# Optimization experiments

Measured on AMD Instinct MI355X. Metric: run time of the kernel, lower is better.

Reference implementation:

```python
"""Hybrid bidirectional encoder trunk, two layers, applied to two request groups with shared weights.

Layer i uses token mixer (i mod 2): 0 = windowed grouped-query attention (+-128 tokens, ALiBi, per-head sink logit),
1 = 2-D neighbourhood attention over a GRID_W-wide token grid with a learned 2-D relative position bias.
In every layer 4 memory cross-attention heads run in parallel with the mixer heads (one combined input
projection, one output projection). Each layer is followed by a gated ConvFFN. Pre-RMSNorm, plain residuals,
final RMSNorm.

Inputs : x_prompt (BATCH, SEQ, D_MODEL), x_sample (DEC_BATCH, DEC_SEQ, D_MODEL),
         mem_prompt (BATCH, MEM_LEN, D_MODEL), mem_sample (DEC_BATCH, MEM_LEN, D_MODEL), weights.
Outputs: (y_prompt (BATCH, SEQ, D_MODEL), y_sample (DEC_BATCH, DEC_SEQ, D_MODEL)).
"""
import jax, jax.numpy as jnp
from jax import lax
import numpy as np

D_MODEL = 1024
BATCH = 32
SEQ = 2048
DEPTH = 2
DEC_BATCH = 1
DEC_SEQ = 16384

HEAD_DIM = 64
N_Q_HEADS = 12
N_KV_HEADS_A = 4
N_MEM_HEADS = 4
MEM_LEN = 256
WINDOW = 128
BLOCK = 128
GRID_W = 64
NA_ROWS_MAX = 8
NA_COLS = 16
D_FF = 2816
CONV_W = 3
EPS = 1e-6
NEG = -1e30
N_LAYERS_A = (DEPTH + 1) // 2
N_LAYERS_B = DEPTH // 2
Q_WIDTH = N_Q_HEADS * HEAD_DIM
KV_WIDTH_A = N_KV_HEADS_A * HEAD_DIM
MEM_WIDTH = N_MEM_HEADS * HEAD_DIM
IN_WIDTH_A = Q_WIDTH + 2 * KV_WIDTH_A + MEM_WIDTH
IN_WIDTH_B = 3 * Q_WIDTH + MEM_WIDTH
MIX_WIDTH = Q_WIDTH + MEM_WIDTH
RPB_ROWS = 2 * NA_ROWS_MAX - 1
RPB_COLS = 2 * NA_COLS - 1


def rms_norm(x, g):
    xf = x.astype(jnp.float32)
    y = xf * lax.rsqrt(jnp.mean(xf * xf, axis=-1, keepdims=True) + EPS)
    return (y * g.astype(jnp.float32)).astype(x.dtype)


def alibi_slopes(n):
    return jnp.asarray((2.0 ** (-8.0 * np.arange(1, n + 1, dtype=np.float32) / n)).astype(np.float32))


def window_gqa(q, k, v, sink):
    """q (B,T,Hq,d), k/v (B,T,Hkv,d), sink (Hq,) -> (B,T,Hq*d). Each query sees |t-s| <= WINDOW."""
    B, T, Hq, d = q.shape
    Hkv = k.shape[2]
    rep = Hq // Hkv
    nb = T // BLOCK
    kb_len = BLOCK + 2 * WINDOW
    kp = jnp.pad(k, ((0, 0), (WINDOW, WINDOW), (0, 0), (0, 0)))
    vp = jnp.pad(v, ((0, 0), (WINDOW, WINDOW), (0, 0), (0, 0)))
    qg = q.reshape(B, T, Hkv, rep, d)
    rel = jnp.arange(BLOCK)[:, None] - jnp.arange(kb_len)[None, :] + WINDOW
    in_window = jnp.abs(rel) <= WINDOW
    alibi = -alibi_slopes(Hq).reshape(Hkv, rep, 1, 1) * jnp.abs(rel).astype(jnp.float32)
    sink_f = sink.astype(jnp.float32).reshape(Hkv, rep, 1)
    scale = HEAD_DIM ** -0.5

    def one_block(j):
        start = j * BLOCK
        qb = lax.dynamic_slice_in_dim(qg, start, BLOCK, axis=1).astype(jnp.float32)
        kb = lax.dynamic_slice_in_dim(kp, start, kb_len, axis=1).astype(jnp.float32)
        vb = lax.dynamic_slice_in_dim(vp, start, kb_len, axis=1).astype(jnp.float32)
        s_pos = start - WINDOW + jnp.arange(kb_len)
        valid = in_window & ((s_pos >= 0) & (s_pos < T))[None, :]
        sc = jnp.einsum('bqgrd,bkgd->bgrqk', qb, kb) * scale + alibi
        sc = jnp.where(valid, sc, NEG)
        m = jnp.maximum(sc.max(axis=-1), sink_f)
        p = jnp.exp(sc - m[..., None])
        denom = p.sum(axis=-1) + jnp.exp(sink_f - m)
        o = jnp.einsum('bgrqk,bkgd->bqgrd', p, vb)
        o = o / jnp.transpose(denom, (0, 3, 1, 2))[..., None]
        return o.astype(q.dtype)

    out = lax.map(one_block, jnp.arange(nb))
    return jnp.moveaxis(out, 0, 1).reshape(B, T, Hq * d)


def neighbourhood_attn(q, k, v, rpb):
    """q/k/v (B,T,H,d), rpb (H,RPB_ROWS,RPB_COLS) -> (B,T,H*d). Token t sits at (t//GRID_W, t%GRID_W)."""
    B, T, H, d = q.shape
    rows = T // GRID_W
    kr = min(NA_ROWS_MAX, rows)
    qg = q.reshape(B, rows, GRID_W, H, d)
    kg = k.reshape(B, rows, GRID_W, H, d)
    vg = v.reshape(B, rows, GRID_W, H, d)
    cols = np.arange(GRID_W)
    c0 = np.clip(cols - NA_COLS // 2, 0, GRID_W - NA_COLS)
    col_idx = c0[:, None] + np.arange(NA_COLS)[None, :]
    dc = col_idx - cols[:, None]
    bias_cols = rpb.astype(jnp.float32)[:, :, dc + NA_COLS - 1]
    scale = HEAD_DIM ** -0.5

    def one_row(r):
        r0 = jnp.clip(r - kr // 2, 0, rows - kr)
        qr = lax.dynamic_index_in_dim(qg, r, axis=1, keepdims=False).astype(jnp.float32)
        kw = lax.dynamic_slice_in_dim(kg, r0, kr, axis=1)
        vw = lax.dynamic_slice_in_dim(vg, r0, kr, axis=1)
        kq = kw[:, :, col_idx].astype(jnp.float32)
        vq = vw[:, :, col_idx].astype(jnp.float32)
        dr = r0 + jnp.arange(kr) - r + NA_ROWS_MAX - 1
        bias = jnp.transpose(bias_cols[:, dr], (0, 2, 1, 3))
        sc = jnp.einsum('bchd,bicjhd->bhcij', qr, kq) * scale + bias[None]
        p = jax.nn.softmax(sc.reshape(B, H, GRID_W, kr * NA_COLS), axis=-1)
        p = p.reshape(B, H, GRID_W, kr, NA_COLS)
        o = jnp.einsum('bhcij,bicjhd->bchd', p, vq)
        return o.astype(q.dtype)

    out = lax.map(one_row, jnp.arange(rows))
    return jnp.moveaxis(out, 0, 1).reshape(B, T, H * d)


def memory_attn(qm, mem_n, w_mem_kv):
    """qm (B,T,Hm,d), mem_n (B,MEM_LEN,D) -> (B,T,Hm*d). Dense attention over the memory tokens."""
    B, T, Hm, d = qm.shape
    kv = mem_n @ w_mem_kv
    km, vm = jnp.split(kv, 2, axis=-1)
    km = km.reshape(B, -1, Hm, d).astype(jnp.float32)
    vm = vm.reshape(B, -1, Hm, d).astype(jnp.float32)
    sc = jnp.einsum('bthd,bmhd->bhtm', qm.astype(jnp.float32), km) * (HEAD_DIM ** -0.5)
    p = jax.nn.softmax(sc, axis=-1)
    o = jnp.einsum('bhtm,bmhd->bthd', p, vm)
    return o.reshape(B, T, Hm * d).astype(qm.dtype)


def conv_ffn(h, w_gate, w_up, conv_w, conv_b, w_down):
    """Gated MLP with a centred depthwise convolution (width CONV_W) on the gate branch before SiLU."""
    T = h.shape[1]
    g = h @ w_gate
    pad = CONV_W // 2
    gp = jnp.pad(g, ((0, 0), (pad, pad), (0, 0)))
    g = sum(gp[:, tap:tap + T] * conv_w[tap] for tap in range(CONV_W)) + conv_b
    return (jax.nn.silu(g) * (h @ w_up)) @ w_down


def trunk(x, mem, g_mix, g_mem, w_in_a, sink_a, w_in_b, rpb_b, w_mem_kv, w_o,
          g_ffn, w_gate, w_up, conv_w, conv_b, w_down, g_final):
    B, T, _ = x.shape
    for i in range(DEPTH):
        h = rms_norm(x, g_mix[i])
        mem_n = rms_norm(mem, g_mem[i])
        j = i // 2
        if i % 2 == 0:
            proj = h @ w_in_a[j]
            q, k, v, qm = jnp.split(proj, [Q_WIDTH, Q_WIDTH + KV_WIDTH_A, Q_WIDTH + 2 * KV_WIDTH_A], axis=-1)
            o_mix = window_gqa(q.reshape(B, T, N_Q_HEADS, HEAD_DIM),
                               k.reshape(B, T, N_KV_HEADS_A, HEAD_DIM),
                               v.reshape(B, T, N_KV_HEADS_A, HEAD_DIM), sink_a[j])
        else:
            proj = h @ w_in_b[j]
            q, k, v, qm = jnp.split(proj, [Q_WIDTH, 2 * Q_WIDTH, 3 * Q_WIDTH], axis=-1)
            o_mix = neighbourhood_attn(q.reshape(B, T, N_Q_HEADS, HEAD_DIM),
                                       k.reshape(B, T, N_Q_HEADS, HEAD_DIM),
                                       v.reshape(B, T, N_Q_HEADS, HEAD_DIM), rpb_b[j])
        o_mem = memory_attn(qm.reshape(B, T, N_MEM_HEADS, HEAD_DIM), mem_n, w_mem_kv[i])
        x = x + jnp.concatenate([o_mix, o_mem], axis=-1) @ w_o[i]
        h = rms_norm(x, g_ffn[i])
        x = x + conv_ffn(h, w_gate[i], w_up[i], conv_w[i], conv_b[i], w_down[i])
    return rms_norm(x, g_final)


def setup_inputs(seed: int = 0) -> dict:
    key = jax.random.key(seed)
    ks = jax.random.split(key, 20)
    f32 = jnp.float32

    def nrm(k, shape, scale):
        return jax.random.normal(k, shape, f32) * scale

    return {
        "x_prompt": nrm(ks[0], (BATCH, SEQ, D_MODEL), 1.0),
        "x_sample": nrm(ks[1], (DEC_BATCH, DEC_SEQ, D_MODEL), 1.0),
        "mem_prompt": nrm(ks[2], (BATCH, MEM_LEN, D_MODEL), 1.0),
        "mem_sample": nrm(ks[3], (DEC_BATCH, MEM_LEN, D_MODEL), 1.0),
        "g_mix": 1.0 + nrm(ks[4], (DEPTH, D_MODEL), 0.02),
        "g_mem": 1.0 + nrm(ks[5], (DEPTH, D_MODEL), 0.02),
        "w_in_a": nrm(ks[6], (N_LAYERS_A, D_MODEL, IN_WIDTH_A), D_MODEL ** -0.5),
        "sink_a": nrm(ks[7], (N_LAYERS_A, N_Q_HEADS), 0.5),
        "w_in_b": nrm(ks[8], (N_LAYERS_B, D_MODEL, IN_WIDTH_B), D_MODEL ** -0.5),
        "rpb_b": nrm(ks[9], (N_LAYERS_B, N_Q_HEADS, RPB_ROWS, RPB_COLS), 0.1),
        "w_mem_kv": nrm(ks[10], (DEPTH, D_MODEL, 2 * MEM_WIDTH), D_MODEL ** -0.5),
        "w_o": nrm(ks[11], (DEPTH, MIX_WIDTH, D_MODEL), MIX_WIDTH ** -0.5),
        "g_ffn": 1.0 + nrm(ks[12], (DEPTH, D_MODEL), 0.02),
        "w_gate": nrm(ks[13], (DEPTH, D_MODEL, D_FF), D_MODEL ** -0.5),
        "w_up": nrm(ks[14], (DEPTH, D_MODEL, D_FF), D_MODEL ** -0.5),
        "conv_w": nrm(ks[15], (DEPTH, CONV_W, D_FF), CONV_W ** -0.5),
        "conv_b": nrm(ks[16], (DEPTH, D_FF), 0.01),
        "w_down": nrm(ks[17], (DEPTH, D_FF, D_MODEL), D_FF ** -0.5),
        "g_final": 1.0 + nrm(ks[18], (D_MODEL,), 0.02),
    }


def reference(x_prompt, x_sample, mem_prompt, mem_sample, g_mix, g_mem, w_in_a, sink_a, w_in_b, rpb_b,
              w_mem_kv, w_o, g_ffn, w_gate, w_up, conv_w, conv_b, w_down, g_final):
    y_prompt = trunk(x_prompt, mem_prompt, g_mix, g_mem, w_in_a, sink_a, w_in_b, rpb_b, w_mem_kv, w_o,
                     g_ffn, w_gate, w_up, conv_w, conv_b, w_down, g_final)
    y_sample = trunk(x_sample, mem_sample, g_mix, g_mem, w_in_a, sink_a, w_in_b, rpb_b, w_mem_kv, w_o,
                     g_ffn, w_gate, w_up, conv_w, conv_b, w_down, g_final)
    return (y_prompt, y_sample)
```

## Files before the change

kernel.hip:

```cpp
#include <hip/hip_runtime.h>
#include <hip/hip_cooperative_groups.h>
#include <cstdio>
#include <cstdint>
namespace cg = cooperative_groups;

#ifndef PROBE_REP
#define PROBE_REP 0
#endif
#define NREP(k) (((PROBE_REP >> (k)) & 1) ? 2 : 1)
#ifndef MK_ONE_LAUNCH
#define MK_ONE_LAUNCH 1
#endif

namespace pg8 {
#define PG8_LAS __attribute__((address_space(3)))
typedef unsigned short bf16_t;
typedef short bf16x8 __attribute__((ext_vector_type(8)));
typedef float f32x4 __attribute__((ext_vector_type(4)));
typedef unsigned u32x4 __attribute__((ext_vector_type(4)));
typedef unsigned u32x2 __attribute__((ext_vector_type(2)));
constexpr int BM = 256, BK = 64, HALF = 128, HTB = HALF * BK * 2, STAGE_BYTES = 8 * HTB, NXCD = 8, WGM = 8;

__host__ __device__ __forceinline__ int lds_byte(int r, int c) { const int st = (r >> 4) * 2 + (c >> 5), rr = r & 15, cc = c & 31, ob = rr * 64 + cc * 2; return st * 1024 + (ob ^ (((ob >> 9) & 1) << 5)); }
__host__ __device__ __forceinline__ void stage_rc(int b, int& R, int& C) { const int st = b / 1024, sb = b % 1024, swz = sb ^ (((sb >> 9) & 1) << 5); R = (st >> 1) * 16 + swz / 64; C = (st & 1) * 32 + (swz % 64) / 2; }
// ... 12 lines not shown
        const int nig = WGM * nN, gid = wgid / nig, fm = gid * WGM, gsz = (nM - fm) < WGM ? (nM - fm) : WGM;
        u.pm = fm + ((wgid % nig) % gsz); u.pn = (wgid % nig) / gsz; return true;
    }
};

__device__ __forceinline__ unsigned cvt_pk_bf16(float lo, float hi) { unsigned r; asm volatile("v_cvt_pk_bf16_f32 %0, %1, %2" : "=v"(r) : "v"(lo), "v"(hi)); return r; }
__device__ __forceinline__ float rstd_of(const float* ss, int row) { const f32x4 p = *(const f32x4*)(ss + (size_t)row * 4); return __builtin_amdgcn_rsqf(((p[0] + p[1]) + (p[2] + p[3])) * (1.0f / 1024.0f) + 1e-6f); }


__device__ __forceinline__ u32x4 xchg8(const u32x4 v) {
    u32x4 r;
#pragma unroll
    for (int i = 0; i < 4; ++i) r[i] = (unsigned)__builtin_amdgcn_update_dpp(0, (int)v[i], 0x128, 0xf, 0xf, true);
    return r;
}
__device__ __forceinline__ u32x4 sel4(bool c, const u32x4 a, const u32x4 b) { u32x4 r; r.x = c ? a.x : b.x; r.y = c ? a.y : b.y; r.z = c ? a.z : b.z; r.w = c ? a.w : b.w; return r; }

struct EpiScaleBf16 {
    static constexpr bool PERM = true;
    bf16_t* O; int ldc; const float* ss;
    __device__ __forceinline__ void operator()(f32x4 (&acc)[2][2][4][2], const Unit& u, int wr, int wc, int fr, int fq) const {
        asm volatile("" : "+v"(fr), "+v"(fq)); asm volatile("" : "+s"(wr), "+s"(wc));
        const bool lo = fr < 8;
        const int row0 = u.pm * BM + wr * 64 + fr, col0 = u.pn * BM + wc * 64 + 8 * fq;
        bf16_t* base = O + (size_t)(u.pm * BM + wr * 64 + (fr & 7)) * ldc + col0 + (lo ? 0 : 32);
#pragma unroll
        for (int ai = 0; ai < 2; ++ai)
#pragma unroll
            for (int m = 0; m < 4; ++m) {
                const float rs = rstd_of(ss, row0 + ai * HALF + m * 16);
                u32x4 w[2];
#pragma unroll
                for (int bj = 0; bj < 2; ++bj) { const f32x4 v0 = acc[ai][bj][m][0] * rs, v1 = acc[ai][bj][m][1] * rs;
                    w[bj].x = cvt_pk_bf16(v0[0], v0[1]); w[bj].y = cvt_pk_bf16(v0[2], v0[3]); w[bj].z = cvt_pk_bf16(v1[0], v1[1]); w[bj].w = cvt_pk_bf16(v1[2], v1[3]); }
                const u32x4 y = xchg8(sel4(lo, w[1], w[0]));
                bf16_t* rp = base + (size_t)(ai * HALF + m * 16) * ldc;
                *(u32x4*)rp = sel4(lo, w[0], y);
                *(u32x4*)(rp + (size_t)8 * ldc) = sel4(lo, y, w[1]);
            }
    }
};

__device__ __forceinline__ f32x4 bf_lo4(unsigned w0, unsigned w1) { return (f32x4){__builtin_bit_cast(float, w0 << 16), __builtin_bit_cast(float, w0 & 0xffff0000u), __builtin_bit_cast(float, w1 << 16), __builtin_bit_cast(float, w1 & 0xffff0000u)}; }
struct EpiResid {
    static constexpr bool PERM = true;
    bf16_t* xb; float* ss; PG8_LAS float* red;
    __device__ __forceinline__ void operator()(f32x4 (&acc)[2][2][4][2], const Unit& u, int wr, int wc, int fr, int fq) const {
        asm volatile("" : "+v"(fr), "+v"(fq)); asm volatile("" : "+s"(wr), "+s"(wc));
        const bool lo = fr < 8;
        const int col0 = u.pn * BM + wc * 64 + 8 * fq;
        bf16_t* base = xb + (size_t)(u.pm * BM + wr * 64 + (fr & 7)) * 1024 + col0 + (lo ? 0 : 32);
#pragma unroll
        for (int ai = 0; ai < 2; ++ai)
#pragma unroll
            for (int m = 0; m < 4; ++m) {
                const int rl = ai * HALF + wr * 64 + m * 16 + fr;
                bf16_t* rp = base + (size_t)(ai * HALF + m * 16) * 1024;
                const u32x4 la = *(const u32x4*)rp, lb = *(const u32x4*)(rp + (size_t)8 * 1024);
                const u32x4 yi = xchg8(sel4(lo, lb, la));
                u32x4 xo[2]; xo[0] = sel4(lo, la, yi); xo[1] = sel4(lo, yi, lb);
                float sq = 0.f; u32x4 w[2];
#pragma unroll
                for (int bj = 0; bj < 2; ++bj) {
                    const f32x4 v0 = acc[ai][bj][m][0] + bf_lo4(xo[bj].x, xo[bj].y), v1 = acc[ai][bj][m][1] + bf_lo4(xo[bj].z, xo[bj].w);
                    sq += (v0[0] * v0[0] + v0[1] * v0[1]) + (v0[2] * v0[2] + v0[3] * v0[3]) + (v1[0] * v1[0] + v1[1] * v1[1]) + (v1[2] * v1[2] + v1[3] * v1[3]);
                    w[bj].x = cvt_pk_bf16(v0[0], v0[1]); w[bj].y = cvt_pk_bf16(v0[2], v0[3]); w[bj].z = cvt_pk_bf16(v1[0], v1[1]); w[bj].w = cvt_pk_bf16(v1[2], v1[3]);
                }
                const u32x4 yo = xchg8(sel4(lo, w[1], w[0]));
                *(u32x4*)rp = sel4(lo, w[0], yo); *(u32x4*)(rp + (size_t)8 * 1024) = sel4(lo, yo, w[1]);
                sq += __shfl_xor(sq, 16); sq += __shfl_xor(sq, 32);
                if (fq == 0) red[rl * 4 + wc] = sq;
            }
        asm volatile("s_waitcnt lgkmcnt(0)" ::: "memory"); __builtin_amdgcn_s_barrier(); asm volatile("" ::: "memory");
        const int tid = threadIdx.x;
        if (tid < 256) { const f32x4 p = *(const PG8_LAS f32x4*)(red + tid * 4); ss[(size_t)(u.pm * BM + tid) * 4 + u.pn] = (p[0] + p[1]) + (p[2] + p[3]); }
    }
};

struct EpiFinal {
    static constexpr bool PERM = true;
    const bf16_t* xb; float* xout; const float* gfin; float* xs; unsigned* cnt; PG8_LAS float* red;
    __device__ __forceinline__ void operator()(f32x4 (&acc)[2][2][4][2], const Unit& u, int wr, int wc, int fr, int fq) const {
        asm volatile("" : "+v"(fr), "+v"(fq)); asm volatile("" : "+s"(wr), "+s"(wc));
        const int col0 = u.pn * BM + wc * 64 + 8 * fq;
#pragma unroll
        for (int ai = 0; ai < 2; ++ai)
#pragma unroll
            for (int m = 0; m < 4; ++m) {
                const int rl = ai * HALF + wr * 64 + m * 16 + fr, row = u.pm * BM + rl;
                const bf16_t* xi = xb + (size_t)row * 1024 + col0;
                float sq = 0.f;
#pragma unroll
                for (int bj = 0; bj < 2; ++bj) {
                    const u32x4 xo = *(const u32x4*)(xi + bj * 32);
                    const f32x4 v0 = acc[ai][bj][m][0] + bf_lo4(xo.x, xo.y), v1 = acc[ai][bj][m][1] + bf_lo4(xo.z, xo.w);
                    sq += (v0[0] * v0[0] + v0[1] * v0[1]) + (v0[2] * v0[2] + v0[3] * v0[3]) + (v1[0] * v1[0] + v1[1] * v1[1]) + (v1[2] * v1[2] + v1[3] * v1[3]);
                    acc[ai][bj][m][0] = v0; acc[ai][bj][m][1] = v1;
                }
                sq += __shfl_xor(sq, 16); sq += __shfl_xor(sq, 32);
                if (fq == 0) red[rl * 4 + wc] = sq;
            }
        asm volatile("s_waitcnt lgkmcnt(0)" ::: "memory"); __builtin_amdgcn_s_barrier(); asm volatile("" ::: "memory");
        const int tid = threadIdx.x;
        unsigned* cw_ = cnt + 64 * u.pm;
        if (tid < 256) {
            const f32x4 p = *(const PG8_LAS f32x4*)(red + tid * 4);
            __hip_atomic_store(xs + (size_t)(u.pm * 4 + u.pn) * 256 + tid, (p[0] + p[1]) + (p[2] + p[3]), __ATOMIC_RELAXED, __HIP_MEMORY_SCOPE_AGENT);
            asm volatile("s_waitcnt vmcnt(0)" ::: "memory");
            if ((tid & 63) == 0) __hip_atomic_fetch_add(cw_, 1u, __ATOMIC_RELAXED, __HIP_MEMORY_SCOPE_AGENT);
        }
        if (tid < 64) {
            unsigned sp = 0u;
            while ((unsigned)__builtin_amdgcn_readfirstlane(__hip_atomic_load(cw_, __ATOMIC_RELAXED, __HIP_MEMORY_SCOPE_AGENT)) < 16u) { __builtin_amdgcn_s_sleep(2); if (++sp > (1u << 24)) break; }
            __builtin_amdgcn_fence(__ATOMIC_ACQUIRE, "agent");
        }
        asm volatile("s_waitcnt vmcnt(0) lgkmcnt(0)" ::: "memory"); __builtin_amdgcn_s_barrier(); asm volatile("" ::: "memory");
        if (tid < 256) {
            const float* xp = xs + (size_t)(u.pm * 4) * 256 + tid;
            const float t0 = __hip_atomic_load(xp, __ATOMIC_RELAXED, __HIP_MEMORY_SCOPE_AGENT), t1 = __hip_atomic_load(xp + 256, __ATOMIC_RELAXED, __HIP_MEMORY_SCOPE_AGENT),
                        t2 = __hip_atomic_load(xp + 512, __ATOMIC_RELAXED, __HIP_MEMORY_SCOPE_AGENT), t3 = __hip_atomic_load(xp + 768, __ATOMIC_RELAXED, __HIP_MEMORY_SCOPE_AGENT);
            red[1024 + tid] = __builtin_amdgcn_rsqf(((t0 + t1) + (t2 + t3)) * (1.0f / 1024.0f) + 1e-6f);
        }
        asm volatile("s_waitcnt lgkmcnt(0)" ::: "memory"); __builtin_amdgcn_s_barrier(); asm volatile("" ::: "memory");
        f32x4 gv[2][2];
#pragma unroll
        for (int bj = 0; bj < 2; ++bj) { gv[bj][0] = *(const f32x4*)(gfin + col0 + bj * 32); gv[bj][1] = *(const f32x4*)(gfin + col0 + bj * 32 + 4); }
#pragma unroll
        for (int ai = 0; ai < 2; ++ai)
#pragma unroll
            for (int m = 0; m < 4; ++m) {
                const int rl = ai * HALF + wr * 64 + m * 16 + fr, row = u.pm * BM + rl;
                const float rs = red[1024 + rl];
                float* xo = xout + (size_t)row * 1024 + col0;
#pragma unroll
                for (int bj = 0; bj < 2; ++bj) { *(f32x4*)(xo + bj * 32) = acc[ai][bj][m][0] * rs * gv[bj][0]; *(f32x4*)(xo + bj * 32 + 4) = acc[ai][bj][m][1] * rs * gv[bj][1]; }
            }
    }
};

struct EpiGateUp {
    static constexpr bool PERM = true;
    bf16_t* act; const float* ss; const float* cw; const float* cb; float* sb; PG8_LAS float* edge;
    __device__ __forceinline__ void operator()(f32x4 (&acc)[2][2][4][2], const Unit& u, int wr, int wc, int fr, int fq) const {
        asm volatile("" : "+v"(fr), "+v"(fq)); asm volatile("" : "+s"(wr), "+s"(wc));
        const int slot0 = wc * 32 + 8 * fq, fcol0 = u.pn * 128 + slot0;
#pragma unroll
        for (int ai = 0; ai < 2; ++ai)
#pragma unroll
            for (int m = 0; m < 4; ++m) {
                const float rs = rstd_of(ss, u.pm * BM + ai * HALF + wr * 64 + m * 16 + fr);
#pragma unroll
                for (int bj = 0; bj < 2; ++bj)
#pragma unroll
                    for (int n = 0; n < 2; ++n) acc[ai][bj][m][n] = acc[ai][bj][m][n] * rs;
            }
        PG8_LAS float* eB = edge + slot0, * eT = edge + 17 * 128 + slot0;
        if (fr == 0 || fr == 15) {
            PG8_LAS float* e0 = (fr == 15 ? eB + 128 : eT) + wr * 4 * 128;
#pragma unroll
            for (int ai = 0; ai < 2; ++ai)
#pragma unroll
                for (int m = 0; m < 4; ++m) { *(PG8_LAS f32x4*)(e0 + (ai * 8 + m) * 128) = acc[ai][0][m][0]; *(PG8_LAS f32x4*)(e0 + (ai * 8 + m) * 128 + 4) = acc[ai][0][m][1]; }
        }
        asm volatile("s_waitcnt lgkmcnt(0)" ::: "memory"); __builtin_amdgcn_s_barrier(); asm volatile("" ::: "memory");
        const PG8_LAS float* rB = eB + wr * 4 * 128, * rT = eT + (wr * 4 + 1) * 128;
        const int rowb = u.pm * BM + wr * 64 + fr;
        u32x2 keep[2][4];
#pragma unroll
        for (int n = 0; n < 2; ++n) {
            const f32x4 w0 = *(const f32x4*)(cw + fcol0 + 4 * n), w1 = *(const f32x4*)(cw + 2816 + fcol0 + 4 * n), w2 = *(const f32x4*)(cw + 5632 + fcol0 + 4 * n), bb = *(const f32x4*)(cb + fcol0 + 4 * n);
#pragma unroll
            for (int ai = 0; ai < 2; ++ai)
#pragma unroll
                for (int m = 0; m < 4; ++m) {
                    const f32x4 ep = *(const PG8_LAS f32x4*)(rB + (ai * 8 + m) * 128 + 4 * n), en = *(const PG8_LAS f32x4*)(rT + (ai * 8 + m) * 128 + 4 * n);
                    f32x4 cv, av;
#pragma unroll
                    for (int e = 0; e < 4; ++e) {
                        const float g = acc[ai][0][m][n][e];
                        const float up = __builtin_bit_cast(float, __builtin_amdgcn_update_dpp(0, __builtin_bit_cast(int, g), 0x111, 0xf, 0xf, true));
                        const float dn = __builtin_bit_cast(float, __builtin_amdgcn_update_dpp(0, __builtin_bit_cast(int, g), 0x101, 0xf, 0xf, true));
                        const float prev = (fr == 0) ? ep[e] : up, next = (fr == 15) ? en[e] : dn;
                        const float c = w0[e] * prev + w1[e] * g + w2[e] * next + bb[e];
                        const float sg = __builtin_amdgcn_rcpf(1.0f + __builtin_amdgcn_exp2f(-1.4426950408889634f * c));
                        cv[e] = c; av[e] = c * sg * acc[ai][1][m][n][e];
                    }
                    const bool seam = (ai == 0 && m == 0) ? (wr == 0 && fr == 0) : ((ai == 1 && m == 3) ? (wr == 1 && fr == 15) : false);
                    if (seam) {
                        float* s = sb + (size_t)((u.pm * 2 + ai) * 3) * 2816 + fcol0 + 4 * n;
                        *(f32x4*)(s) = acc[ai][0][m][n]; *(f32x4*)(s + 2816) = cv; *(f32x4*)(s + 5632) = acc[ai][1][m][n];
                    }
                    {
                        u32x2 w; w.x = cvt_pk_bf16(av[0], av[1]); w.y = cvt_pk_bf16(av[2], av[3]);
                        if (n == 0) keep[ai][m] = w;
                        else if (!seam) { u32x4 w4; w4.x = keep[ai][m].x; w4.y = keep[ai][m].y; w4.z = w.x; w4.w = w.y; *(u32x4*)(act + ilv_off(rowb + ai * HALF + m * 16, fcol0, 2816)) = w4; }
                    }
                }
        }
    }
};

template <class Epi, class Sched, bool ALIGN_EPI = true, bool SP2 = true>
__device__ __forceinline__ void gemm_phase(PG8_LAS unsigned char* lds, const Gemm g, const Sched& S, const Epi& E) {
    int tid = threadIdx.x; asm volatile("" : "+v"(tid));
    const int wid = __builtin_amdgcn_readfirstlane(tid >> 6), lane = tid & 63, wr = wid >> 2, wc = wid & 3, fr = lane & 15, fq = lane >> 4;
    const int K = g.K, nt = K / BK;
    unsigned voffA[2], voffB[2];
#pragma unroll
    for (int i = 0; i < 2; ++i) { int R, C; stage_rc(tid * 16 + i * 8192, R, C); const int Rb = Epi::PERM ? (64 * (R >> 5) + perm32(R & 31)) : R;
        voffA[i] = g.ailv ? (unsigned)ilv_off(R, C, K) * 2u : (unsigned)(R * K + C) * 2u; voffB[i] = (unsigned)(Rb * K + C) * 2u; }
    const size_t kstep = (size_t)(BK * 2), kstepA = g.ailv ? 2 * kstep : kstep;
    const size_t hstepA = (size_t)HALF * K * 2, hstepB = (size_t)32 * K * 2;
    const size_t tstep = 2 * hstepA;
    const unsigned ldsw = (unsigned)wid * 1024u;
    const int aoff = lds_byte(wr * 64 + fr, fq * 8), boff = lds_byte(wc * 32 + fr, fq * 8);
#define PG8_SA(b, h) (((b) * 2 + (h)) * HTB)
#define PG8_SB(b, h) ((4 + (b) * 2 + (h)) * HTB)
#define PG8_STAGE(bufoff, gbase, voff) do { _Pragma("unroll") for (int _i = 0; _i < 2; ++_i) \
// ... 265 lines not shown
}
template <int UN> __device__ __forceinline__ void kt_store(const KRegs<UN>& R, LAS unsigned char* kt, int kl_lo, int kl_hi) {
    const int total = (kl_hi - kl_lo) * 8;
#pragma unroll
    for (int uu = 0; uu < UN; ++uu) {
        const int idx = threadIdx.x + uu * NWAVES * 64;
        if (idx < total) { const int kl = kl_lo + (idx >> 3), c = idx & 7; *(LAS u32x4*)(kt + kl * 128 + ((c ^ ((kl >> 1) & 7)) << 4)) = R.a[uu]; }
    }
}
__device__ __forceinline__ void load_kfrag_lds(bf16x8 (&f)[4], const LAS unsigned char* kt, int kl  , int hi) {
    const LAS unsigned char* p = kt + kl * 128; const int sw = (kl >> 1) & 7;
#pragma unroll
    for (int ks = 0; ks < 4; ++ks) f[ks] = *(const LAS bf16x8*)(p + (((2 * ks + hi) ^ sw) << 4));
}
__device__ __forceinline__ void load_frag4(bf16x8 (&f)[4], const bf16* p) {
#pragma unroll
    for (int ks = 0; ks < 4; ++ks) f[ks] = *(const bf16x8*)(p + 16 * ks);
}
__device__ __forceinline__ void attn_step(f32x16& s, float& m, float& l, f32x16 (&o)[2], const LAS unsigned char* vt, int VSb, int kb0, int lane) {
    float mxa = fmaxf(fmaxf(s[0], s[1]), s[2]), mxb = fmaxf(fmaxf(s[3], s[4]), s[5]);
    mxa = fmaxf(fmaxf(mxa, s[6]), s[7]); mxb = fmaxf(fmaxf(mxb, s[8]), s[9]); mxa = fmaxf(fmaxf(mxa, s[10]), s[11]); mxb = fmaxf(fmaxf(mxb, s[12]), s[13]); mxa = fmaxf(fmaxf(mxa, s[14]), s[15]);
    float mx = fmaxf(mxa, mxb);
    mx = fmaxf(mx, __shfl_xor(mx, 32));
    if (__any(mx > m + 8.0f)) {
        const float mn = fmaxf(m, mx);
        const float corr = __builtin_amdgcn_exp2f(m - mn);
        m = mn; l = l * corr;
#pragma unroll
        for (int d = 0; d < 2; ++d) o[d] = o[d] * corr;
    }
    float sum = 0.f;
#pragma unroll
    for (int i = 0; i < 16; ++i) { s[i] = __builtin_amdgcn_exp2f(s[i] - m); sum += s[i]; }
    sum += __shfl_xor(sum, 32);
    l = l + sum;
    bf16x8 pb[2];
#pragma unroll
    for (int st = 0; st < 2; ++st) {
        u32x4 w; w.x = pg8::cvt_pk_bf16(s[8 * st + 0], s[8 * st + 1]); w.y = pg8::cvt_pk_bf16(s[8 * st + 2], s[8 * st + 3]); w.z = pg8::cvt_pk_bf16(s[8 * st + 4], s[8 * st + 5]); w.w = pg8::cvt_pk_bf16(s[8 * st + 6], s[8 * st + 7]);
        pb[st] = __builtin_bit_cast(bf16x8, w);
    }
    const int dl = lane & 31, hi = lane >> 5;
#pragma unroll
    for (int db = 0; db < 2; ++db)
#pragma unroll
        for (int st = 0; st < 2; ++st) {
            const LAS unsigned char* p = vt + (size_t)(32 * db + dl) * VSb + (size_t)(kb0 + 16 * st + 4 * hi) * 2;
            const s16x4 a0 = *(const LAS s16x4*)p, a1 = *(const LAS s16x4*)(p + 16);
            const bf16x8 a = __builtin_shufflevector(a0, a1, 0, 1, 2, 3, 4, 5, 6, 7);
            o[db] = MFMA32(a, pb[st], o[db]);
        }
}
__device__ __forceinline__ void store_o(const f32x16 (&o)[2], float l, bf16* orow, int hi) {
    const float inv = 1.0f / l;
#pragma unroll
    for (int db = 0; db < 2; ++db)
#pragma unroll
        for (int ig = 0; ig < 4; ++ig) {
            u32x2 w; w.x = pg8::cvt_pk_bf16(o[db][4 * ig] * inv, o[db][4 * ig + 1] * inv); w.y = pg8::cvt_pk_bf16(o[db][4 * ig + 2] * inv, o[db][4 * ig + 3] * inv);
            *(u32x2*)(orow + 32 * db + 8 * ig + 4 * hi) = w;
        }
}
__device__ __forceinline__ void tile_seq(int pm, int& seq, int& jb, int& T, int& seqbase) {
    if (pm < 256) { seq = pm >> 3; jb = pm & 7; T = 2048; seqbase = seq * 2048; } else { seq = 32; jb = pm - 256; T = 16384; seqbase = MPROMPT; }
}

__device__ __forceinline__ void window_chunk(const LAS unsigned char* vt, int VSb, const LAS unsigned char* kt, const bf16x8 (&qf)[4], bf16* O, int seqbase, int T, int jb, int g, int r, int qc, float sink, int lane) {
    const int q = lane & 31, hi = lane >> 5, hq = 3 * g + r, t0 = 256 * jb + 32 * qc, t = t0 + q;
    const float slope2 = exp2f(-8.0f * (float)(hq + 1) / 12.0f) * LOG2E;
    float m = sink * LOG2E, l = 1.0f;
    f32x16 o[2];
#pragma unroll
    for (int i = 0; i < 16; ++i) { o[0][i] = 0.f; o[1][i] = 0.f; }
    const int kb_lo = (t0 / 32 - 4) > 0 ? (t0 / 32 - 4) : 0, kb_hi = (t0 / 32 + 4) < (T / 32 - 1) ? (t0 / 32 + 4) : (T / 32 - 1);
    for (int kb = kb_lo; kb <= kb_hi; ++kb) {
        const int kbl = 32 * kb - 256 * jb + 128;
        bf16x8 kf[4]; load_kfrag_lds(kf, kt, kbl + q, hi);
        f32x16 s;
#pragma unroll
        for (int i = 0; i < 16; ++i) s[i] = 0.f;
#pragma unroll
        for (int ks = 0; ks < 4; ++ks) s = MFMA32(kf[ks], qf[ks], s);
        const float base = (float)(t - 32 * kb - 4 * hi);
#pragma unroll
        for (int i = 0; i < 16; ++i) { const float d = base - (float)((i & 3) + 8 * (i >> 2)); s[i] = fmaf(s[i], CSC, -slope2 * fabsf(d)); }
        if (kb == t0 / 32 - 4 || kb == t0 / 32 + 4) {
#pragma unroll
            for (int i = 0; i < 16; ++i) { const float d = base - (float)((i & 3) + 8 * (i >> 2)); if (fabsf(d) > 128.0f) s[i] = -INFINITY; }
        }
        attn_step(s, m, l, o, vt, VSb, kbl, lane);
    }
    store_o(o, l, O + (size_t)(seqbase + t) * 1024 + hq * 64, hi);
}
__device__ __forceinline__ void mem_chunk(const LAS unsigned char* vt, int VSb, const LAS unsigned char* kt, const bf16x8 (&qf)[4], bf16* obase, int row0, int lane) {
    const int q = lane & 31, hi = lane >> 5;
    float m = -1e30f, l = 0.f;
    f32x16 o[2];
#pragma unroll
    for (int i = 0; i < 16; ++i) { o[0][i] = 0.f; o[1][i] = 0.f; }
    for (int kb = 0; kb < 8; ++kb) {
        bf16x8 kf[4]; load_kfrag_lds(kf, kt, 32 * kb + q, hi);
        f32x16 s;
#pragma unroll
        for (int i = 0; i < 16; ++i) s[i] = 0.f;
#pragma unroll
        for (int ks = 0; ks < 4; ++ks) s = MFMA32(kf[ks], qf[ks], s);
#pragma unroll
        for (int i = 0; i < 16; ++i) s[i] = s[i] * CSC;
        attn_step(s, m, l, o, vt, VSb, 32 * kb, lane);
    }
    store_o(o, l, obase + (size_t)(row0 + q) * 1024, hi);
}
__device__ __forceinline__ void na_chunk(const LAS unsigned char* vt, int VSb, const LAS float* rpbL, const bf16* kptr  , bf16* optr  ,
                                         const bf16x8 (&qf)[4], bf16x8 (&kf)[4], bf16x8 (&kf1)[4], int row_q, int c, int col0, int r0q, int kr_lo, int kr_hi, int klo, int lane) {
    const int hi = lane >> 5;
    int c0 = c - 8; c0 = c0 < 0 ? 0 : c0; c0 = c0 > 48 ? 48 : c0;
    float m = -1e30f, l = 0.f;
    f32x16 o[2];
#pragma unroll
    for (int i = 0; i < 16; ++i) { o[0][i] = 0.f; o[1][i] = 0.f; }
    int dcc[16];
#pragma unroll
    for (int ii = 0; ii < 16; ++ii) { const int kc = col0 + crow(ii, hi); dcc[ii] = ((unsigned)(kc - c0) < 16u) ? (kc - c + 15) : 31; }
    bf16x8 kn[4];
    for (int kr = kr_lo; kr <= kr_hi; ++kr) {
        if (kr + 2 <= kr_hi) load_frag4(kn, kptr + (size_t)(kr + 2 - kr_lo) * 64 * 2560);
        f32x16 s;
#pragma unroll
        for (int ii = 0; ii < 16; ++ii) s[ii] = 0.f;
#pragma unroll
        for (int ks = 0; ks < 4; ++ks) s = MFMA32(kf[ks], qf[ks], s);
        const int br = ((unsigned)(kr - r0q) < 8u) ? (kr - row_q + 7) : 15;
        const LAS float* brow = rpbL + br * 32;
#pragma unroll
        for (int ii = 0; ii < 16; ++ii) s[ii] = fmaf(s[ii], CSC, brow[dcc[ii]]);
        attn_step(s, m, l, o, vt, VSb, (kr - klo) * 64 + col0, lane);
#pragma unroll
        for (int ks = 0; ks < 4; ++ks) { kf[ks] = kf1[ks]; kf1[ks] = kn[ks]; }
    }
    store_o(o, l, optr, hi);
}

#define LDS_BARRIER() do { asm volatile("s_waitcnt lgkmcnt(0)" ::: "memory"); __builtin_amdgcn_s_barrier(); asm volatile("" ::: "memory"); } while (0)
constexpr int MEM_KT_OFF = 34816;
__device__ __forceinline__ void mem_units(LAS unsigned char* lds, const bf16* proj, int qpitch, int qcol, const bf16* mkv, int layer, bf16* O, int wave, int lane, int vcu) {
    const int N = NTILE * 4, G = gridDim.x;
    VRegs<2> VR; KRegs<4> KR; bf16x8 qn[4];
    const int ql = (lane & 31), qh = 8 * (lane >> 5);
    if (vcu < N) { const int hm = vcu / NTILE, pm = vcu - hm * NTILE; int seq, jb, T, seqbase; tile_seq(pm, seq, jb, T, seqbase);
        vt_load<2>(VR, mkv + layer * 512 + 256 + hm * 64, 1024, seq * 256, 0, 256); kt_load<4>(KR, mkv + layer * 512 + hm * 64, 1024, seq * 256, 0, 256);
        load_frag4(qn, proj + qcol + hm * 64 + (size_t)(pm * 256 + 32 * wave + ql) * qpitch + qh); }
    for (int u = vcu; u < N; u += G) {
        const int hm = u / NTILE, pm = u - hm * NTILE; int seq, jb, T, seqbase; tile_seq(pm, seq, jb, T, seqbase);
        bf16x8 qf[4];
#pragma unroll
        for (int ks = 0; ks < 4; ++ks) qf[ks] = qn[ks];
        LDS_BARRIER();
        vt_store<2>(VR, lds, 260, 0, 256); kt_store<4>(KR, lds + MEM_KT_OFF, 0, 256);
        LDS_BARRIER();
        const int un = u + G;
        if (un < N) { const int hm2 = un / NTILE, pm2 = un - hm2 * NTILE; int seq2, jb2, T2, sb2; tile_seq(pm2, seq2, jb2, T2, sb2);
            vt_load<2>(VR, mkv + layer * 512 + 256 + hm2 * 64, 1024, seq2 * 256, 0, 256); kt_load<4>(KR, mkv + layer * 512 + hm2 * 64, 1024, seq2 * 256, 0, 256);
            load_frag4(qn, proj + qcol + hm2 * 64 + (size_t)(pm2 * 256 + 32 * wave + ql) * qpitch + qh); }
        mem_chunk(lds, 260 * 2, lds + MEM_KT_OFF, qf, O + 768 + hm * 64, pm * 256 + 32 * wave, lane);
    }
}

#define LOAD_ARGS() \
// ... 106 lines not shown
        if (IN(pb + 2)) {
            LOAD_ARGS();
            pg8::Gemm g{OB, Wo + (size_t)layer * 1024 * 1024, MTOK, D, D, 0}; pg8::StaticOrder S; S.init(MTOK, D, G, bx);
            pg8::EpiResid E{XB, SS, ldsx};
            pg8::gemm_phase<pg8::EpiResid, pg8::StaticOrder>(lds, g, S, E);
        }
        SEAM(pb + 2);
        if (IN(pb + 3)) {
            LOAD_ARGS();
            const float* conv_w = ARG(15); const float* conv_b = ARG(16);
            pg8::Gemm g{XB, Wgu + (size_t)layer * 5632 * 1024, MTOK, 5632, D, 0}; pg8::StaticOrder S; S.init(MTOK, 5632, G, bx);
            pg8::EpiGateUp E{ACT, SS, conv_w + (size_t)layer * 3 * FF, conv_b + (size_t)layer * FF, SB, ldsx};
            if (tid < 128) { ldsx[tid] = 0.f; ldsx[(17 + 16) * 128 + tid] = 0.f; }
            __syncthreads();
            for (int rep = 0; rep < NREP(6); ++rep) pg8::gemm_phase<pg8::EpiGateUp, pg8::StaticOrder>(lds, g, S, E);
        }
        SEAM(pb + 3);
        if (IN(pb + 4)) {
            LOAD_ARGS();
            const float* conv_w = ARG(15);
            const float* cw = conv_w + (size_t)layer * 3 * FF;
            for (int idx = bx * (NWAVES * 64) + tid; idx < NTILE * 2 * FF; idx += G * NWAVES * 64) {
                const int col = idx % FF, pw = idx / FF, pm = pw >> 1, which = pw & 1;
                const float part = SB[(size_t)(pw * 3 + 1) * FF + col], uu = SB[(size_t)(pw * 3 + 2) * FF + col];
                const bool seq_start = (pm < 256) ? ((pm & 7) == 0) : (pm == 256);
                const bool seq_end = (pm < 256) ? ((pm & 7) == 7) : (pm == NTILE - 1);
                float c = part;
                if (which == 0) { if (!seq_start) c += cw[col] * SB[(size_t)(((pm - 1) * 2 + 1) * 3) * FF + col]; }
                else { if (!seq_end) c += cw[2 * FF + col] * SB[(size_t)(((pm + 1) * 2) * 3) * FF + col]; }
                const float sg = 1.0f / (1.0f + __builtin_amdgcn_exp2f(-LOG2E * c));
                ACT[pg8::ilv_off(pm * 256 + (which ? 255 : 0), col, FF)] = (bf16)f2bf(c * sg * uu);
            }
        }
        SEAM(pb + 4);
        if (IN(pb + 5)) {
            LOAD_ARGS();
            pg8::Gemm g{ACT, Wd + (size_t)layer * 1024 * FF, MTOK, D, FF, 1}; pg8::StaticOrder S; S.init(MTOK, D, G, bx);
            if constexpr (layer == 0) {
                pg8::EpiResid E{XB, SS, ldsx};
                pg8::gemm_phase<pg8::EpiResid, pg8::StaticOrder>(lds, g, S, E);
            } else {
                pg8::EpiFinal E{XB, out, ARG(18), (float*)(ws + WS_XS), (unsigned*)(ws + WS_CTL) + CW_PANEL, ldsx};
                pg8::gemm_phase<pg8::EpiFinal, pg8::StaticOrder>(lds, g, S, E);
            }
        }
        if constexpr (layer == 0) { SEAM(pb + 5); }
#undef IN
#undef SEAM
}

__global__ void __launch_bounds__(NWAVES * 64, 2) mega_fwd(Args args) {
    extern __shared__ __attribute__((aligned(16))) unsigned char lds_raw[];
    LAS unsigned char* lds = (LAS unsigned char*)lds_raw;
    const int G = gridDim.x, bx = blockIdx.x;
    if (threadIdx.x < 16) ((volatile LAS unsigned*)(lds + MISC_OFF))[threadIdx.x] = 0u;
    __syncthreads();
    { const CAS Args* apc_ = (const CAS Args*)__builtin_amdgcn_kernarg_segment_ptr(); if (apc_->ph_hi - apc_->ph_lo > 1 && threadIdx.x == 0) (void)xb_add((unsigned*)(apc_->ws + WS_CTL) + XB_XCNT(xb_xcc_id()), 1u); }
#define PHASE_TID() int tid = threadIdx.x; asm volatile("" : "+v"(tid)); const int lane = tid & 63, wave = __builtin_amdgcn_readfirstlane(tid >> 6); (void)lane; (void)wave;
    LAS float* ldsx = (LAS float*)(lds + LDS_X_OFF);

    int lo, hi_ph; { const CAS Args* ap0 = (const CAS Args*)__builtin_amdgcn_kernarg_segment_ptr(); lo = ap0->ph_lo; hi_ph = ap0->ph_hi; }
#define IN(k) (lo <= (k) && (k) < hi_ph)
#define SEAM(k) do { if (IN(k) && IN((k) + 1)) { if ((k) == 0) cg::this_grid().sync(); else { const CAS Args* apb_ = (const CAS Args*)__builtin_amdgcn_kernarg_segment_ptr(); asm volatile("" : "+s"(apb_)); xcd_barrier((unsigned*)(apb_->ws + WS_CTL), (volatile LAS unsigned*)(lds + MISC_OFF)); } } } while (0)

    if (IN(0)) {
        LOAD_ARGS(); PHASE_TID();
        const float* x_prompt = ARG(0); const float* x_sample = ARG(1); const float* mem_prompt = ARG(2); const float* mem_sample = ARG(3); const float* g_mix = ARG(4); const float* g_mem = ARG(5);
        const float* w_in_a = ARG(6); const float* w_in_b = ARG(8); const float* w_mem_kv = ARG(10); const float* w_o = ARG(11); const float* g_ffn = ARG(12); const float* w_gate = ARG(13); const float* w_up = ARG(14); const float* w_down = ARG(17);
        LAS float* scr = (LAS float*)(lds + wave * 16384);
        const int gw = bx * NWAVES + wave, NGW = G * NWAVES;
        constexpr int I_INA = 16 * 48, I_INB = 16 * 80, I_MKV = 16 * 16, I_O = 16 * 32, I_G = 16 * 88, I_D = 44 * 32;
        constexpr int NITEMS = I_INA + I_INB + 2 * I_MKV + 2 * I_O + 4 * I_G + 2 * I_D;
        for (int rep = 0; rep < NREP(0); ++rep) {
        for (int it = gw; it < NITEMS; it += NGW) {
            int r = it;
            if (r < I_INA) { p0_transpose_item(w_in_a, 1024, 1536, WinA, 0, 0, g_mix, scr, r, lane); continue; } r -= I_INA;
            if (r < I_INB) { p0_transpose_item(w_in_b, 1024, 2560, WinB, 0, 0, g_mix + 1024, scr, r, lane); continue; } r -= I_INB;
            if (r < 2 * I_MKV) { const int li = r / I_MKV; p0_transpose_item(w_mem_kv + (size_t)li * 1024 * 512, 1024, 512, Wmkv, li * 512, 0, g_mem + li * 1024, scr, r % I_MKV, lane); continue; } r -= 2 * I_MKV;
            if (r < 2 * I_O) { const int li = r / I_O; p0_transpose_item(w_o + (size_t)li * 1024 * 1024, 1024, 1024, Wo + (size_t)li * 1024 * 1024, 0, 0, nullptr, scr, r % I_O, lane); continue; } r -= 2 * I_O;
            if (r < 4 * I_G) { const int li = r / (2 * I_G), rr = r % (2 * I_G), isup = rr / I_G;
                p0_transpose_item((isup ? w_up : w_gate) + (size_t)li * 1024 * FF, 1024, FF, Wgu + (size_t)li * 5632 * 1024, 0, 1 + isup, g_ffn + li * 1024, scr, rr % I_G, lane); continue; } r -= 4 * I_G;
            { const int li = r / I_D; p0_transpose_item(w_down + (size_t)li * FF * 1024, FF, 1024, Wd + (size_t)li * 1024 * FF, 0, 0, nullptr, scr, r % I_D, lane); }
        }
        constexpr int RU = 4;
        for (int m0 = gw; m0 < MTOK + MMEM; m0 += RU * NGW) {
            f32x4 v[RU][4];
#pragma unroll
            for (int r = 0; r < RU; ++r) {
                const int m = m0 + r * NGW;
                if (m < MTOK + MMEM) {
                    const float* xr = m < MPROMPT ? x_prompt + (size_t)m * D : m < MTOK ? x_sample + (size_t)(m - MPROMPT) * D : (m - MTOK) < 8192 ? mem_prompt + (size_t)(m - MTOK) * D : mem_sample + (size_t)(m - MTOK - 8192) * D;
                    const f32x4* xp = (const f32x4*)xr + lane;
#pragma unroll
                    for (int j = 0; j < 4; ++j) v[r][j] = xp[64 * j];
                }
            }
#pragma unroll
            for (int r = 0; r < RU; ++r) {
                const int m = m0 + r * NGW;
                if (m < MTOK + MMEM) {
                    float sq = 0.f;
#pragma unroll
                    for (int j = 0; j < 4; ++j) sq += (v[r][j].x * v[r][j].x + v[r][j].y * v[r][j].y) + (v[r][j].z * v[r][j].z + v[r][j].w * v[r][j].w);
                    sq = wave_sum(sq);
                    bf16* orow = m < MTOK ? XB + (size_t)m * D : MB + (size_t)(m - MTOK) * D;
                    float* ssrow = m < MTOK ? SS + (size_t)m * 4 : SSM + (size_t)(m - MTOK) * 4;
                    u32x2* o8 = (u32x2*)orow + lane;
#pragma unroll
                    for (int j = 0; j < 4; ++j) { u32x2 w; w.x = pk2(v[r][j].x, v[r][j].y); w.y = pk2(v[r][j].z, v[r][j].w); o8[64 * j] = w; }
                    if (lane == 0) *(f32x4*)ssrow = (f32x4){sq, 0.f, 0.f, 0.f};
                }
            }
        }
        }
    }
    SEAM(0);

    layer_phases<0>(lds, ldsx, lo, hi_ph, G, bx);
    layer_phases<1>(lds, ldsx, lo, hi_ph, G, bx);
#undef IN
#undef SEAM
}

constexpr int N_PHASES = 13;
extern "C" void kernel_launch(void* const* d_in, const int* in_sizes, int n_in, void* d_out, int out_size, void* d_ws, size_t ws_size, hipStream_t stream) {
    static int grid = 0;
    if (grid == 0) {
        if (n_in != 19 || out_size != MTOK * D || ws_size < WS_END) { fprintf(stderr, "kernel_launch: unexpected shapes n_in %d out %d ws %zu\n", n_in, out_size, ws_size); grid = -1; return; }
        int dev = 0, cus = 0, per_cu = 0;
        if (hipGetDevice(&dev) != hipSuccess || hipDeviceGetAttribute(&cus, hipDeviceAttributeMultiprocessorCount, dev) != hipSuccess) { grid = -1; return; }
        if (hipFuncSetAttribute((const void*)mega_fwd, hipFuncAttributeMaxDynamicSharedMemorySize, LDS_BYTES) != hipSuccess) { fprintf(stderr, "kernel_launch: hipFuncSetAttribute failed\n"); grid = -1; return; }
        if (hipOccupancyMaxActiveBlocksPerMultiprocessor(&per_cu, (const void*)mega_fwd, NWAVES * 64, LDS_BYTES) != hipSuccess || per_cu < 1) { fprintf(stderr, "kernel_launch: occupancy query says %d\n", per_cu); per_cu = 1; }
        (void)hipGetLastError();
        grid = cus * 1;
    }
    if (grid < 0) return;
    if (hipMemsetAsync((char*)d_ws + WS_CTL, 0, CTL_ZERO_BYTES, stream) != hipSuccess) { fprintf(stderr, "kernel_launch: memset failed\n"); return; }
    Args a{};
    for (int i = 0; i < 19; ++i) a.in[i] = (const float*)d_in[i];
    a.out = (float*)d_out; a.ws = (unsigned char*)d_ws;
#if MK_ONE_LAUNCH
    a.ph_lo = 0; a.ph_hi = N_PHASES;
    void* kargs[] = {&a};
    hipError_t e = hipLaunchCooperativeKernel((const void*)mega_fwd, dim3(grid), dim3(NWAVES * 64), kargs, LDS_BYTES, stream);
    if (e != hipSuccess) fprintf(stderr, "cooperative launch failed: %s (grid %d)\n", hipGetErrorString(e), grid);
#else
    for (int p = 0; p < N_PHASES; ++p) { a.ph_lo = p; a.ph_hi = p + 1; hipLaunchKernelGGL(mega_fwd, dim3(grid), dim3(NWAVES * 64), LDS_BYTES, stream, a); }
#endif
}
```

Before: 4.866 ms.

## Coalesce final epilogue I/O via lane exchange, simplify ALiBi bias, revert input cast loop

The final-RMSNorm GEMM epilogue now reads the residual and writes the fp32 output with a lane-exchange (xchg8/sel4) pattern, so each lane touches contiguous 32-byte runs across paired rows instead of strided partial rows. The windowed attention replaces the abs-based ALiBi bias with a linear fma on off-diagonal key blocks, where the sign of the distance is known. The phase-0 input conversion goes back to a simple per-row helper call, dropping the 4-row unrolled batch of loads. The exchange adds shuffle work, and the simpler conversion loop may have fewer loads in flight per wave.

```diff
diff --git a/kernel.hip b/kernel.hip
--- a/kernel.hip
+++ b/kernel.hip
@@ -118,17 +118,21 @@
     const bf16_t* xb; float* xout; const float* gfin; float* xs; unsigned* cnt; PG8_LAS float* red;
     __device__ __forceinline__ void operator()(f32x4 (&acc)[2][2][4][2], const Unit& u, int wr, int wc, int fr, int fq) const {
         asm volatile("" : "+v"(fr), "+v"(fq)); asm volatile("" : "+s"(wr), "+s"(wc));
+        const bool lo = fr < 8;
         const int col0 = u.pn * BM + wc * 64 + 8 * fq;
 #pragma unroll
         for (int ai = 0; ai < 2; ++ai)
 #pragma unroll
             for (int m = 0; m < 4; ++m) {
-                const int rl = ai * HALF + wr * 64 + m * 16 + fr, row = u.pm * BM + rl;
-                const bf16_t* xi = xb + (size_t)row * 1024 + col0;
+                const int rl = ai * HALF + wr * 64 + m * 16 + fr;
+                const bf16_t* rp = xb + (size_t)(u.pm * BM + wr * 64 + (fr & 7) + ai * HALF + m * 16) * 1024 + col0 + (lo ? 0 : 32);
+                const u32x4 la = *(const u32x4*)rp, lb = *(const u32x4*)(rp + (size_t)8 * 1024);
+                const u32x4 yi = xchg8(sel4(lo, lb, la));
+                u32x4 xo2[2]; xo2[0] = sel4(lo, la, yi); xo2[1] = sel4(lo, yi, lb);
                 float sq = 0.f;
 #pragma unroll
                 for (int bj = 0; bj < 2; ++bj) {
-                    const u32x4 xo = *(const u32x4*)(xi + bj * 32);
+                    const u32x4 xo = xo2[bj];
                     const f32x4 v0 = acc[ai][bj][m][0] + bf_lo4(xo.x, xo.y), v1 = acc[ai][bj][m][1] + bf_lo4(xo.z, xo.w);
                     sq += (v0[0] * v0[0] + v0[1] * v0[1]) + (v0[2] * v0[2] + v0[3] * v0[3]) + (v1[0] * v1[0] + v1[1] * v1[1]) + (v1[2] * v1[2] + v1[3] * v1[3]);
                     acc[ai][bj][m][0] = v0; acc[ai][bj][m][1] = v1;
@@ -165,11 +169,17 @@
         for (int ai = 0; ai < 2; ++ai)
 #pragma unroll
             for (int m = 0; m < 4; ++m) {
-                const int rl = ai * HALF + wr * 64 + m * 16 + fr, row = u.pm * BM + rl;
+                const int rl = ai * HALF + wr * 64 + m * 16 + fr;
                 const float rs = red[1024 + rl];
-                float* xo = xout + (size_t)row * 1024 + col0;
-#pragma unroll
-                for (int bj = 0; bj < 2; ++bj) { *(f32x4*)(xo + bj * 32) = acc[ai][bj][m][0] * rs * gv[bj][0]; *(f32x4*)(xo + bj * 32 + 4) = acc[ai][bj][m][1] * rs * gv[bj][1]; }
+                float* xo = xout + (size_t)(u.pm * BM + wr * 64 + (fr & 7) + ai * HALF + m * 16) * 1024 + col0 + (lo ? 0 : 4);
+#pragma unroll
+                for (int bj = 0; bj < 2; ++bj) {
+                    const f32x4 w0 = acc[ai][bj][m][0] * rs * gv[bj][0], w1 = acc[ai][bj][m][1] * rs * gv[bj][1];
+                    const u32x4 u0 = __builtin_bit_cast(u32x4, w0), u1 = __builtin_bit_cast(u32x4, w1);
+                    const u32x4 y = xchg8(sel4(lo, u1, u0));
+                    *(u32x4*)(xo + bj * 32) = sel4(lo, u0, y);
+                    *(u32x4*)(xo + (size_t)8 * 1024 + bj * 32) = sel4(lo, y, u1);
+                }
             }
     }
 };
@@ -601,8 +611,14 @@
 #pragma unroll
         for (int ks = 0; ks < 4; ++ks) s = MFMA32(kf[ks], qf[ks], s);
         const float base = (float)(t - 32 * kb - 4 * hi);
-#pragma unroll
-        for (int i = 0; i < 16; ++i) { const float d = base - (float)((i & 3) + 8 * (i >> 2)); s[i] = fmaf(s[i], CSC, -slope2 * fabsf(d)); }
+        if (kb != t0 / 32) {
+            const float ks = (kb < t0 / 32) ? slope2 : -slope2, A = -ks * base;
+#pragma unroll
+            for (int i = 0; i < 16; ++i) s[i] = fmaf(s[i], CSC, fmaf((float)((i & 3) + 8 * (i >> 2)), ks, A));
+        } else {
+#pragma unroll
+            for (int i = 0; i < 16; ++i) { const float d = base - (float)((i & 3) + 8 * (i >> 2)); s[i] = fmaf(s[i], CSC, -slope2 * fabsf(d)); }
+        }
         if (kb == t0 / 32 - 4 || kb == t0 / 32 + 4) {
 #pragma unroll
             for (int i = 0; i < 16; ++i) { const float d = base - (float)((i & 3) + 8 * (i >> 2)); if (fabsf(d) > 128.0f) s[i] = -INFINITY; }
@@ -875,35 +891,9 @@
                 p0_transpose_item((isup ? w_up : w_gate) + (size_t)li * 1024 * FF, 1024, FF, Wgu + (size_t)li * 5632 * 1024, 0, 1 + isup, g_ffn + li * 1024, scr, rr % I_G, lane); continue; } r -= 4 * I_G;
             { const int li = r / I_D; p0_transpose_item(w_down + (size_t)li * FF * 1024, FF, 1024, Wd + (size_t)li * 1024 * FF, 0, 0, nullptr, scr, r % I_D, lane); }
         }
-        constexpr int RU = 4;
-        for (int m0 = gw; m0 < MTOK + MMEM; m0 += RU * NGW) {
-            f32x4 v[RU][4];
-#pragma unroll
-            for (int r = 0; r < RU; ++r) {
-                const int m = m0 + r * NGW;
-                if (m < MTOK + MMEM) {
-                    const float* xr = m < MPROMPT ? x_prompt + (size_t)m * D : m < MTOK ? x_sample + (size_t)(m - MPROMPT) * D : (m - MTOK) < 8192 ? mem_prompt + (size_t)(m - MTOK) * D : mem_sample + (size_t)(m - MTOK - 8192) * D;
-                    const f32x4* xp = (const f32x4*)xr + lane;
-#pragma unroll
-                    for (int j = 0; j < 4; ++j) v[r][j] = xp[64 * j];
-                }
-            }
-#pragma unroll
-            for (int r = 0; r < RU; ++r) {
-                const int m = m0 + r * NGW;
-                if (m < MTOK + MMEM) {
-                    float sq = 0.f;
-#pragma unroll
-                    for (int j = 0; j < 4; ++j) sq += (v[r][j].x * v[r][j].x + v[r][j].y * v[r][j].y) + (v[r][j].z * v[r][j].z + v[r][j].w * v[r][j].w);
-                    sq = wave_sum(sq);
-                    bf16* orow = m < MTOK ? XB + (size_t)m * D : MB + (size_t)(m - MTOK) * D;
-                    float* ssrow = m < MTOK ? SS + (size_t)m * 4 : SSM + (size_t)(m - MTOK) * 4;
-                    u32x2* o8 = (u32x2*)orow + lane;
-#pragma unroll
-                    for (int j = 0; j < 4; ++j) { u32x2 w; w.x = pk2(v[r][j].x, v[r][j].y); w.y = pk2(v[r][j].z, v[r][j].w); o8[64 * j] = w; }
-                    if (lane == 0) *(f32x4*)ssrow = (f32x4){sq, 0.f, 0.f, 0.f};
-                }
-            }
+        for (int m = gw; m < MTOK + MMEM; m += NGW) {
+            if (m < MTOK) { const float* xr = m < MPROMPT ? x_prompt + (size_t)m * D : x_sample + (size_t)(m - MPROMPT) * D; row_to_bf16(xr, XB + (size_t)m * D, SS + (size_t)m * 4, lane); }
+            else { const int mm = m - MTOK; const float* xr = mm < 8192 ? mem_prompt + (size_t)mm * D : mem_sample + (size_t)(mm - 8192) * D; row_to_bf16(xr, MB + (size_t)mm * D, SSM + (size_t)mm * 4, lane); }
         }
         }
     }
```

New measurement: 4.785 ms. Within noise of the previous version (-1.7%).
